# Performance work log

Hardware: AMD Instinct MI355X
Metric: run time of the kernel (lower is better)

## Reference

```python
"""One inference step (1 layer) of a hybrid decoder: parallel gated token mixers
(causal chunked spatial-gating MLP + short gated convolution), cross-attention into
256 memory tokens, squared-ReLU MLP, pre-RMSNorm, final RMSNorm.

Inputs:
  x_prompt    (BATCH, SEQ, D_MODEL)          new sequences, positions 0..SEQ-1
  x_sample    (DEC_BATCH, DEC_SEQ, D_MODEL)  new tokens at positions PAST_LEN..PAST_LEN+DEC_SEQ-1
  state_conv  (DEPTH, DEC_BATCH, CONV_W-1, B_WIDTH)          last 2 pre-conv rows (C * xin)
  cache_mem_k (DEPTH, DEC_BATCH, N_MEM, X_HEADS, X_HEAD_DIM) memory keys
  cache_mem_v (DEPTH, DEC_BATCH, N_MEM, X_HEADS, X_HEAD_DIM) memory values
  mem_prompt  (BATCH, N_MEM, D_MODEL)        memory tokens of the prompt group
  followed by the learned weights (leading DEPTH axis).

Returns the tuple
  (y_prompt      (BATCH, SEQ, D_MODEL),
   y_sample      (DEC_BATCH, DEC_SEQ, D_MODEL),
   mem_k_prompt  (DEPTH, BATCH, N_MEM, X_HEADS, X_HEAD_DIM),
   mem_v_prompt  (DEPTH, BATCH, N_MEM, X_HEADS, X_HEAD_DIM),
   conv_prompt   (DEPTH, BATCH, CONV_W-1, B_WIDTH),
   conv_sample   (DEPTH, DEC_BATCH, CONV_W-1, B_WIDTH),
   chunk_v_sample(DEPTH, DEC_BATCH, DEC_SEQ, A_WIDTH))
"""
import jax, jax.numpy as jnp
from jax import lax
import numpy as np

D_MODEL = 2048
BATCH = 4
SEQ = 2048
DEPTH = 1
DEC_BATCH = 128
DEC_SEQ = 8

CHUNK = 128
A_WIDTH = 1024
A_GROUPS = 4
A_GROUP_DIM = A_WIDTH // A_GROUPS
B_WIDTH = 1024
CONV_W = 3
N_MEM = 256
X_HEADS = 4
X_HEAD_DIM = D_MODEL // X_HEADS
D_FF = 4 * D_MODEL
EPS = 1e-6
IN_WIDTHS = (A_WIDTH, A_WIDTH, B_WIDTH, B_WIDTH, B_WIDTH, D_MODEL, D_MODEL)
IN_WIDTH = sum(IN_WIDTHS)
IN_SPLITS = tuple(int(s) for s in np.cumsum(IN_WIDTHS)[:-1])


def rmsnorm(x, g):
    xf = x.astype(jnp.float32)
    r = lax.rsqrt(jnp.mean(xf * xf, axis=-1, keepdims=True) + EPS)
    return (xf * r).astype(x.dtype) * g


def layernorm(x, g, b):
    xf = x.astype(jnp.float32)
    mu = jnp.mean(xf, axis=-1, keepdims=True)
    var = jnp.mean(jnp.square(xf - mu), axis=-1, keepdims=True)
    return ((xf - mu) * lax.rsqrt(var + EPS)).astype(x.dtype) * g + b


def chunk_spatial_gate(u, v, w_s, b_s):
    """u * (tril(W_s) v + b) within chunks of CHUNK positions.
    u, v: (N, T, A_WIDTH); T is a multiple of CHUNK, or T < CHUNK (first rows of a new chunk).
    w_s: (A_GROUPS, CHUNK, CHUNK); b_s: (A_GROUPS, CHUNK)."""
    n, t, _ = v.shape
    L = CHUNK if t % CHUNK == 0 else t
    nc = t // L
    mask = jnp.tril(jnp.ones((L, L), dtype=bool))
    ws = jnp.where(mask, w_s[:, :L, :L], 0).astype(v.dtype)
    vc = v.reshape(n, nc, L, A_GROUPS, A_GROUP_DIM)
    z = jnp.einsum("gts,bcsgd->bctgd", ws, vc) + b_s[:, :L].T[None, None, :, :, None]
    return u * z.reshape(n, t, A_WIDTH)


def causal_dwconv(p, prev, w):
    """Depthwise causal conv of width CONV_W. p: (N, T, W); prev: (N, CONV_W-1, W); w: (CONV_W, W)."""
    t = p.shape[1]
    xp = jnp.concatenate([prev, p], axis=1)
    y = sum(w[k] * xp[:, k:k + t] for k in range(CONV_W))
    return y, xp[:, t:]


def mem_kv(mem, g_mem, w_k, w_v):
    n = mem.shape[0]
    mn = rmsnorm(mem, g_mem)
    k = (mn @ w_k).reshape(n, N_MEM, X_HEADS, X_HEAD_DIM)
    v = (mn @ w_v).reshape(n, N_MEM, X_HEADS, X_HEAD_DIM)
    return k, v


def cross_attn(hn, k, v, w_q, w_xo):
    n, t, _ = hn.shape
    q = (hn @ w_q).reshape(n, t, X_HEADS, X_HEAD_DIM)
    s = jnp.einsum("bthd,bmhd->bhtm", q, k).astype(jnp.float32) * (X_HEAD_DIM ** -0.5)
    p = jax.nn.softmax(s, axis=-1).astype(v.dtype)
    o = jnp.einsum("bhtm,bmhd->bthd", p, v).reshape(n, t, D_MODEL)
    return o @ w_xo


def layer(x, conv_prev, k_mem, v_mem, norm_mix_g, w_in, ln_v_g, ln_v_b, w_spatial, b_spatial,
          conv_w, w_branch_a, w_branch_b, w_mix_out, norm_x_g, w_q, w_x_out, norm_mlp_g, w_up, w_down):
    xn = rmsnorm(x, norm_mix_g)
    u, v, bg, cg, xin, ga, gb = jnp.split(xn @ w_in, IN_SPLITS, axis=-1)
    v = layernorm(v, ln_v_g, ln_v_b)
    y_a = chunk_spatial_gate(u, v, w_spatial, b_spatial)
    conv, conv_state = causal_dwconv(cg * xin, conv_prev, conv_w)
    y_b = bg * conv
    merged = jax.nn.sigmoid(ga) * (y_a @ w_branch_a) + jax.nn.sigmoid(gb) * (y_b @ w_branch_b)
    h = x + merged @ w_mix_out
    h = h + cross_attn(rmsnorm(h, norm_x_g), k_mem, v_mem, w_q, w_x_out)
    h = h + jnp.square(jax.nn.relu(rmsnorm(h, norm_mlp_g) @ w_up)) @ w_down
    return h, v, conv_state


def setup_inputs(seed: int = 0) -> dict:
    key = jax.random.key(seed)
    ks = jax.random.split(key, 32)
    f32 = jnp.float32

    def nrm(k, shape, scale=1.0):
        return jax.random.normal(k, shape, f32) * scale

    def gain(k, shape):
        return 1.0 + 0.1 * jax.random.normal(k, shape, f32)

    return {
        "x_prompt": nrm(ks[0], (BATCH, SEQ, D_MODEL)),
        "x_sample": nrm(ks[1], (DEC_BATCH, DEC_SEQ, D_MODEL)),
        "state_conv": nrm(ks[2], (DEPTH, DEC_BATCH, CONV_W - 1, B_WIDTH)),
        "cache_mem_k": nrm(ks[3], (DEPTH, DEC_BATCH, N_MEM, X_HEADS, X_HEAD_DIM)),
        "cache_mem_v": nrm(ks[4], (DEPTH, DEC_BATCH, N_MEM, X_HEADS, X_HEAD_DIM)),
        "mem_prompt": nrm(ks[5], (BATCH, N_MEM, D_MODEL)),
        "norm_mix_g": gain(ks[6], (DEPTH, D_MODEL)),
        "w_in": nrm(ks[7], (DEPTH, D_MODEL, IN_WIDTH), D_MODEL ** -0.5),
        "ln_v_g": gain(ks[8], (DEPTH, A_WIDTH)),
        "ln_v_b": nrm(ks[9], (DEPTH, A_WIDTH), 0.02),
        "w_spatial": nrm(ks[10], (DEPTH, A_GROUPS, CHUNK, CHUNK), CHUNK ** -0.5),
        "b_spatial": gain(ks[11], (DEPTH, A_GROUPS, CHUNK)),
        "conv_w": nrm(ks[12], (DEPTH, CONV_W, B_WIDTH), CONV_W ** -0.5),
        "w_branch_a": nrm(ks[13], (DEPTH, A_WIDTH, D_MODEL), A_WIDTH ** -0.5),
        "w_branch_b": nrm(ks[14], (DEPTH, B_WIDTH, D_MODEL), B_WIDTH ** -0.5),
        "w_mix_out": nrm(ks[15], (DEPTH, D_MODEL, D_MODEL), D_MODEL ** -0.5),
        "norm_x_g": gain(ks[16], (DEPTH, D_MODEL)),
        "norm_mem_g": gain(ks[17], (DEPTH, D_MODEL)),
        "w_q": nrm(ks[18], (DEPTH, D_MODEL, D_MODEL), D_MODEL ** -0.5),
        "w_k": nrm(ks[19], (DEPTH, D_MODEL, D_MODEL), D_MODEL ** -0.5),
        "w_v": nrm(ks[20], (DEPTH, D_MODEL, D_MODEL), D_MODEL ** -0.5),
        "w_x_out": nrm(ks[21], (DEPTH, D_MODEL, D_MODEL), D_MODEL ** -0.5),
        "norm_mlp_g": gain(ks[22], (DEPTH, D_MODEL)),
        "w_up": nrm(ks[23], (DEPTH, D_MODEL, D_FF), D_MODEL ** -0.5),
        "w_down": nrm(ks[24], (DEPTH, D_FF, D_MODEL), D_FF ** -0.5),
        "norm_final_g": gain(ks[25], (D_MODEL,)),
    }


def reference(x_prompt, x_sample, state_conv, cache_mem_k, cache_mem_v, mem_prompt,
              norm_mix_g, w_in, ln_v_g, ln_v_b, w_spatial, b_spatial, conv_w,
              w_branch_a, w_branch_b, w_mix_out, norm_x_g, norm_mem_g, w_q, w_k, w_v,
              w_x_out, norm_mlp_g, w_up, w_down, norm_final_g):
    hp, hs = x_prompt, x_sample
    mem_k_list, mem_v_list, conv_p_list, conv_s_list, chunk_v_list = [], [], [], [], []
    for l in range(DEPTH):
        lp = (norm_mix_g[l], w_in[l], ln_v_g[l], ln_v_b[l], w_spatial[l], b_spatial[l], conv_w[l],
              w_branch_a[l], w_branch_b[l], w_mix_out[l], norm_x_g[l], w_q[l], w_x_out[l],
              norm_mlp_g[l], w_up[l], w_down[l])
        k_p, v_p = mem_kv(mem_prompt, norm_mem_g[l], w_k[l], w_v[l])
        zero_prev = jnp.zeros((hp.shape[0], CONV_W - 1, B_WIDTH), hp.dtype)
        hp, _, conv_p = layer(hp, zero_prev, k_p, v_p, *lp)
        hs, v_s, conv_s = layer(hs, state_conv[l], cache_mem_k[l], cache_mem_v[l], *lp)
        mem_k_list.append(k_p)
        mem_v_list.append(v_p)
        conv_p_list.append(conv_p)
        conv_s_list.append(conv_s)
        chunk_v_list.append(v_s)
    y_prompt = rmsnorm(hp, norm_final_g)
    y_sample = rmsnorm(hs, norm_final_g)
    mem_k_prompt = jnp.stack(mem_k_list, axis=0)
    mem_v_prompt = jnp.stack(mem_v_list, axis=0)
    conv_prompt = jnp.stack(conv_p_list, axis=0)
    conv_sample = jnp.stack(conv_s_list, axis=0)
    chunk_v_sample = jnp.stack(chunk_v_list, axis=0)
    return (y_prompt, y_sample, mem_k_prompt, mem_v_prompt, conv_prompt, conv_sample, chunk_v_sample)
```

## Files before the change

kernel.hip:

```cpp
#include <hip/hip_runtime.h>
#include <hip/hip_cooperative_groups.h>
#include <cstdio>
#include <cstdint>
namespace cg = cooperative_groups;

#define LAS __attribute__((address_space(3)))
typedef unsigned short bf16_t;
typedef short bf16x8 __attribute__((ext_vector_type(8)));
typedef float f32x4 __attribute__((ext_vector_type(4)));
typedef float f32x2 __attribute__((ext_vector_type(2)));
typedef unsigned u32x4 __attribute__((ext_vector_type(4)));
typedef unsigned u32x2 __attribute__((ext_vector_type(2)));

constexpr int DM = 2048, MP = 8192, MS = 1024, MT = MP + MS  ;
constexpr int NIN = 9216, FF = 8192, NMEM = 256, XH = 4, XD = 512;
constexpr int C_U = 0, C_V = 1024, C_BG = 2048, C_CG = 3072, C_XIN = 4096, C_GA = 5120, C_GB = 7168;
constexpr float EPS = 1e-6f, QSCALE = 0.04419417382415922f  ;
constexpr size_t O_Y = 0, O_MK = 18874368, O_MV = 20971520, O_CP = 23068672, O_CS = 23076864, O_CV = 23339008;
constexpr size_t MiB = 1u << 20;
constexpr size_t WS_CTL = 0, CTL_BYTES = 1 * MiB;
constexpr size_t WS_WIN = 2 * MiB;
constexpr size_t WS_WA = 54 * MiB, WS_WB = 58 * MiB;
constexpr size_t WS_WMIX = 62 * MiB, WS_WQ = 70 * MiB, WS_WXO = 78 * MiB;
constexpr size_t WS_WUP = 86 * MiB;
// ... 102 lines not shown
        for (int t = 0; t < nt; t += 2) {
            const bool last = (t == nt - 2);
            const char* a1 = cA + (size_t)(t + 1) * kstep;
            const char* a2 = last ? nA : cA + (size_t)(t + 2) * kstep; const char* b2 = last ? nB : cB + (size_t)(t + 2) * kstep;
            const char* a3 = a2 + kstep; const char* b3 = b2 + kstep;
            if constexpr (Epi::MIDK) { if (t == (nt >> 1)) E.mid(acc, cur, wr, wc, fr, fq); }
            PG8_LDB(B0, 0, 0); PG8_LDB(B1, 0, 1); PG8_SCHED; PG8_LDA(At, 0, 0); PG8_STAGE(PG8_SA(1, 1), a1 + hstepA, voffA);
            PG8_WAIT_V(8); PG8_WAIT_L(0); PG8_BAR; PG8_MMA(0, 0, At, B0); PG8_MMA(0, 1, At, B1); PG8_BAR; PG8_SCHED;
            PG8_LDA(At, 0, 1); PG8_STAGE(PG8_SB(0, 0), b2, voffB); PG8_STAGE(PG8_SB(0, 1), b2 + hstepB, voffB); PG8_STAGE(PG8_SA(0, 0), a2, voffA);
            PG8_WAIT_V(8); PG8_WAIT_L(0); PG8_BAR; PG8_MMA(1, 0, At, B0); PG8_MMA(1, 1, At, B1); PG8_BAR; PG8_SCHED;
            PG8_LDB(B0, 1, 0); PG8_LDB(B1, 1, 1); PG8_SCHED; PG8_LDA(At, 1, 0); PG8_STAGE(PG8_SA(0, 1), a2 + hstepA, voffA);
            PG8_WAIT_V(8); PG8_WAIT_L(0); PG8_BAR; PG8_MMA(0, 0, At, B0); PG8_MMA(0, 1, At, B1); PG8_BAR; PG8_SCHED;
            PG8_LDA(At, 1, 1); PG8_STAGE(PG8_SB(1, 0), b3, voffB); PG8_STAGE(PG8_SB(1, 1), b3 + hstepB, voffB); PG8_STAGE(PG8_SA(1, 0), a3, voffA);
            PG8_WAIT_V(8); PG8_WAIT_L(0); PG8_BAR; PG8_MMA(1, 0, At, B0); PG8_MMA(1, 1, At, B1); PG8_BAR; PG8_SCHED;
        }
        if constexpr (ALIGN_EPI) { if (wr == 0) PG8_BAR; }
        if constexpr (!Epi::AFTER_DRAIN) { int fr_ = fr, fq_ = fq; asm volatile("" : "+v"(fr_), "+v"(fq_)); E(acc, cur, wr, wc, fr_, fq_); }
        if (!has_next) break;
#pragma unroll
        for (int a = 0; a < 2; ++a)
#pragma unroll
            for (int b = 0; b < 2; ++b)
#pragma unroll
                for (int m = 0; m < 4; ++m)
#pragma unroll
                    for (int n = 0; n < 2; ++n) acc[a][b][m][n] = (f32x4){0.f, 0.f, 0.f, 0.f};
        cur = nxt; cA = nA; cB = nB; ++ui;
        if constexpr (ALIGN_EPI) { if (wr == 1) PG8_BAR; }
    }
    PG8_WAIT_V(0);
    if constexpr (!ALIGN_EPI) { if (wr == 0) PG8_BAR; }
    PG8_BAR;
    if constexpr (Epi::AFTER_DRAIN) { E.fused(acc, cur, wr, wc, fr, fq, lds, wid, lane); }
#undef PG8_SA
#undef PG8_SB
#undef PG8_STAGE
#undef PG8_LDA
#undef PG8_LDB
#undef PG8_MMA
#undef PG8_WAIT_V
#undef PG8_WAIT_L
#undef PG8_BAR
#undef PG8_SCHED
}

struct SchedRect {
    const char* A; const char* B; size_t atile, btile; int nM, nN, G, c, NT;
    __device__ __forceinline__ bool next(int i, Unit& u) const {
        const int L = i * G + c; if (L >= nM * nN) return false;
        int pm, pn; rect_order(L, nM, nN, pm, pn);
        u.A = A + (size_t)pm * atile; u.B = B + (size_t)pn * btile; u.orow = pm * BM; u.ocol = pn * BM; u.aux = 0; u.nkt = NT; return true;
    }
};
struct SchedIn {
    const char* A; const char* B; int G, c;
    __device__ __forceinline__ bool next(int i, Unit& u) const {
        const int L = i * G + c; if (L >= 1296 + 64) return false;
        int pm, pn;
        if (L < 1296) { rect_order(L, 36, 36, pm, pn); u.orow = pm * BM; u.ocol = pn * BM; u.aux = 0; }
        else { const int l = L - 1296; pm = 36 + (l & 3); pn = 36 + (l >> 2); u.orow = (pm - 36) * BM; u.ocol = (pn - 36) * BM; u.aux = 1; }
        u.A = A + (size_t)pm * (BM * DM * 2); u.B = B + (size_t)pn * (BM * DM * 2); u.nkt = DM / BK; return true;
    }
};
struct SchedSp {
    const char* WSP; const char* VT; int G, c;
    __device__ __forceinline__ bool next(int i, Unit& u) const {
        const int L = i * G + c; if (L >= 256) return false;
        const int chunk = L >> 2, p = (L >> 1) & 1, gi = L & 1, g = 2 * p + gi;
        u.A = WSP + (size_t)p * (256 * 128 * 2); u.B = VT + ((size_t)chunk * 1024 + g * 256) * 128 * 2; u.orow = chunk * 128; u.ocol = g * 256; u.aux = gi; u.nkt = 2; return true;
    }
};
struct SchedS {
    const char* Q; const char* KP; int G, c;
    __device__ __forceinline__ bool next(int i, Unit& u) const {
        const int L = i * G + c; if (L >= 128 || i > 0) return false;
        const int b = L >> 5, h = (L >> 3) & 3, p = L & 7;
        u.A = Q + ((size_t)(b * 2048 + p * 256) * DM + h * XD) * 2; u.B = KP + ((size_t)(b * 256) * DM + h * XD) * 2;
        u.orow = (b * 4 + h) * 2048 + p * 256; u.ocol = 0; u.aux = 0; u.nkt = XD / BK; return true;
    }
};
struct SchedO {
    const char* PS; const char* VPT; int G, c;
    __device__ __forceinline__ bool next(int i, Unit& u) const {
        const int L = i * G + c; if (L >= 256) return false;
        const int b = L >> 6, h = (L >> 4) & 3, p = (L >> 1) & 7, pn = L & 1;
        u.A = PS + ((size_t)((b * 4 + h) * 2048 + p * 256) * 256) * 2; u.B = VPT + ((size_t)(b * 2048 + h * XD + pn * 256) * 256) * 2;
        u.orow = b * 2048 + p * 256; u.ocol = h * XD + pn * 256; u.aux = 0; u.nkt = 4; return true;
    }
};


struct SchedTail {
    const char* A; const char* B; size_t atile, btile; int NT, G, c; bool tail;
    __device__ __forceinline__ bool next(int i, Unit& u) const {
        if (!tail) { const int L = i * G + c; if (L >= 288) return false; int pm, pn; rect_order(L, 36, 8, pm, pn);
            u.A = A + (size_t)pm * atile; u.B = B + (size_t)pn * btile; u.orow = pm * BM; u.ocol = pn * BM; u.aux = 0; u.nkt = NT; return true; }
        const int vcu = (c & 7) * 32 + (c >> 3);
        if (i == 0) { const int pm = vcu >> 3, pn = vcu & 7; u.A = A + (size_t)pm * atile; u.B = B + (size_t)pn * btile; u.orow = pm * BM; u.ocol = pn * BM; u.aux = 0; u.nkt = NT; return true; }
        if (i == 1) { const int t = vcu >> 3, s = vcu & 7, pm = 32 + (t >> 3), pn = t & 7, nk = NT >> 3;
            u.A = A + (size_t)pm * atile + (size_t)(s * nk) * (BK * 2); u.B = B + (size_t)pn * btile + (size_t)(s * nk) * (BK * 2);
            u.orow = (t >> 3) * BM; u.ocol = pn * BM; u.aux = 1 + s; u.nkt = nk; return true; }
        return false;
    }
};
#define EPI_ROWS_BEGIN _Pragma("unroll") for (int ai = 0; ai < 2; ++ai) _Pragma("unroll") for (int m = 0; m < 4; ++m) { const int rl = ai * HALF + wr * 64 + m * 16 + fr;
#define EPI_ROWS_END }

struct EpiIn {
    static constexpr bool PERM = true, AFTER_DRAIN = false, MIDK = false;
    bf16_t* P1; float* memk; float* memv; bf16_t* KP; bf16_t* VPT;
    __device__ __forceinline__ void operator()(const f32x4 (&acc)[2][2][4][2], const Unit& u, int wr, int wc, int fr, int fq) const {
        const int cl0 = wc * 32 + 8 * fq;
        if (u.aux == 0) {
            const bool gate = u.ocol >= C_GA;
            EPI_ROWS_BEGIN
                bf16_t* rowp = P1 + (size_t)(u.orow + rl) * NIN + u.ocol + cl0;
#pragma unroll
                for (int bj = 0; bj < 2; ++bj) { f32x4 v0 = acc[ai][bj][m][0], v1 = acc[ai][bj][m][1];
                    if (gate) {
                        const f32x4 g0 = acc[ai][1][m][0], g1 = acc[ai][1][m][1];
#pragma unroll
                        for (int e = 0; e < 4; ++e) { const float sb0 = sigmoidf_(g0[e]), sb1 = sigmoidf_(g1[e]);
                            if (bj == 0) { v0[e] = sigmoidf_(v0[e]) * __builtin_amdgcn_rcpf(fmaxf(sb0, 1e-30f)); v1[e] = sigmoidf_(v1[e]) * __builtin_amdgcn_rcpf(fmaxf(sb1, 1e-30f)); }
                            else { v0[e] = fmaxf(sb0, 1e-30f); v1[e] = fmaxf(sb1, 1e-30f); } } }
                    u32x4 w; w.x = cvt_pk_bf16(v0[0], v0[1]); w.y = cvt_pk_bf16(v0[2], v0[3]); w.z = cvt_pk_bf16(v1[0], v1[1]); w.w = cvt_pk_bf16(v1[2], v1[3]);
                    *(u32x4*)(rowp + bj * HALF) = w; }
            EPI_ROWS_END
        } else {
            const bool isV = u.ocol >= DM; const int cb = u.ocol - (isV ? DM : 0) + cl0;
            float* fo = isV ? memv : memk;
            EPI_ROWS_BEGIN
                const int row = u.orow + rl;
#pragma unroll
                for (int bj = 0; bj < 2; ++bj) { const f32x4 v0 = acc[ai][bj][m][0], v1 = acc[ai][bj][m][1]; const int col = cb + bj * HALF;
                    *(f32x4*)(fo + (size_t)row * DM + col) = v0; *(f32x4*)(fo + (size_t)row * DM + col + 4) = v1;
                    u32x4 w; w.x = cvt_pk_bf16(v0[0], v0[1]); w.y = cvt_pk_bf16(v0[2], v0[3]); w.z = cvt_pk_bf16(v1[0], v1[1]); w.w = cvt_pk_bf16(v1[2], v1[3]);
                    if (!isV) { *(u32x4*)(KP + (size_t)row * DM + col) = w; }
                    else { bf16_t* vp = VPT + ((size_t)(row >> 8) * DM + col) * 256 + (row & 255);
                        vp[0 * 256] = (bf16_t)(w.x & 0xffff); vp[1 * 256] = (bf16_t)(w.x >> 16); vp[2 * 256] = (bf16_t)(w.y & 0xffff); vp[3 * 256] = (bf16_t)(w.y >> 16);
                        vp[4 * 256] = (bf16_t)(w.z & 0xffff); vp[5 * 256] = (bf16_t)(w.z >> 16); vp[6 * 256] = (bf16_t)(w.w & 0xffff); vp[7 * 256] = (bf16_t)(w.w >> 16); } }
            EPI_ROWS_END
        }
    }
};
struct EpiSp {
    static constexpr bool PERM = true, AFTER_DRAIN = false, MIDK = false;
    const bf16_t* P1; const float* bsp; bf16_t* YA;
    __device__ __forceinline__ void operator()(const f32x4 (&acc)[2][2][4][2], const Unit& u, int wr, int wc, int fr, int fq) const {
        const int g = u.ocol >> 8, cl0 = wc * 32 + 8 * fq;
#pragma unroll
        for (int ai = 0; ai < 2; ++ai) if (ai == u.aux) {
#pragma unroll
            for (int m = 0; m < 4; ++m) { const int t = wr * 64 + m * 16 + fr; const int row = u.orow + t; const float bs = bsp[g * 128 + t];
#pragma unroll
                for (int bj = 0; bj < 2; ++bj) { const int col = u.ocol + bj * HALF + cl0;
                    const u32x4 uw = *(const u32x4*)(P1 + (size_t)row * NIN + C_U + col); float uf[8]; unpack8(uw, uf);
                    const f32x4 v0 = acc[ai][bj][m][0], v1 = acc[ai][bj][m][1];
                    u32x4 w; w.x = cvt_pk_bf16(uf[0] * (v0[0] + bs), uf[1] * (v0[1] + bs)); w.y = cvt_pk_bf16(uf[2] * (v0[2] + bs), uf[3] * (v0[3] + bs));
                    w.z = cvt_pk_bf16(uf[4] * (v1[0] + bs), uf[5] * (v1[1] + bs)); w.w = cvt_pk_bf16(uf[6] * (v1[2] + bs), uf[7] * (v1[3] + bs));
                    *(u32x4*)(YA + (size_t)row * DM + col) = w; } }
        }
    }
};
struct EpiMerged {
    static constexpr bool PERM = true, AFTER_DRAIN = false, MIDK = true;
    const bf16_t* P1; bf16_t* MRG;
    __device__ __forceinline__ void mid(f32x4 (&acc)[2][2][4][2], const Unit& u, int wr, int wc, int fr, int fq) const {
        asm volatile("" : "+v"(fr), "+v"(fq));
        const bf16_t* pb = P1 + (size_t)(u.orow + wr * 64 + fr) * NIN + C_GA + (u.ocol >> 7) * 256 + wc * 32 + 8 * fq;
#pragma unroll
        for (int ai = 0; ai < 2; ++ai) {
            u32x4 r[4][2];
#pragma unroll
            for (int m = 0; m < 4; ++m)
#pragma unroll
                for (int bj = 0; bj < 2; ++bj) r[m][bj] = *(const u32x4*)(pb + (size_t)(ai * HALF + m * 16) * NIN + bj * 256);
#pragma unroll
            for (int m = 0; m < 4; ++m)
#pragma unroll
                for (int bj = 0; bj < 2; ++bj) { float f[8]; unpack8(r[m][bj], f);
#pragma unroll
                    for (int e = 0; e < 4; ++e) { acc[ai][bj][m][0][e] *= f[e]; acc[ai][bj][m][1][e] *= f[4 + e]; } }
            asm volatile("" ::: "memory");
        }
    }
    __device__ __forceinline__ void operator()(const f32x4 (&acc)[2][2][4][2], const Unit& u, int wr, int wc, int fr, int fq) const {
        const int cl0 = wc * 32 + 8 * fq;
        const bf16_t* pb = P1 + (size_t)(u.orow + wr * 64 + fr) * NIN + C_GA + (u.ocol >> 7) * 256 + 128 + cl0;
        EPI_ROWS_BEGIN
            const int row = u.orow + rl;
#pragma unroll
            for (int bj = 0; bj < 2; ++bj) { const int col = u.ocol + bj * HALF + cl0;
                float sb[8]; unpack8(*(const u32x4*)(pb + (size_t)(ai * HALF + m * 16) * NIN + bj * 256), sb);
                const f32x4 v0 = acc[ai][bj][m][0], v1 = acc[ai][bj][m][1];
                u32x4 w; w.x = cvt_pk_bf16(v0[0] * sb[0], v0[1] * sb[1]); w.y = cvt_pk_bf16(v0[2] * sb[2], v0[3] * sb[3]); w.z = cvt_pk_bf16(v1[0] * sb[4], v1[1] * sb[5]); w.w = cvt_pk_bf16(v1[2] * sb[6], v1[3] * sb[7]);
                *(u32x4*)(MRG + (size_t)row * DM + col) = w; }
        EPI_ROWS_END
    }
};
struct EpiRes {
    static constexpr bool PERM = false, AFTER_DRAIN = false, MIDK = false;
    const float* resA; const float* resB; int split; float* out;
    __device__ __forceinline__ void operator()(const f32x4 (&acc)[2][2][4][2], const Unit& u, int wr, int wc, int fr, int fq) const {
        const float* rbase = (u.orow < split) ? resA + (size_t)u.orow * DM : resB + (size_t)(u.orow - split) * DM;
        float* obase = out + (size_t)u.orow * DM;
        EPI_ROWS_BEGIN
#pragma unroll
            for (int bj = 0; bj < 2; ++bj)
#pragma unroll
                for (int n = 0; n < 2; ++n) { const size_t off = (size_t)rl * DM + u.ocol + bj * HALF + wc * 32 + 16 * n + 4 * fq;
                    const f32x4 r = *(const f32x4*)(rbase + off); *(f32x4*)(obase + off) = r + acc[ai][bj][m][n]; }
        EPI_ROWS_END
    }
};
template <int MODE  > struct EpiBf {
    static constexpr bool PERM = true, AFTER_DRAIN = false, MIDK = false;
    bf16_t* O; int ldc; float scale;
    __device__ __forceinline__ void operator()(const f32x4 (&acc)[2][2][4][2], const Unit& u, int wr, int wc, int fr, int fq) const {
        const int cl0 = wc * 32 + 8 * fq;
        EPI_ROWS_BEGIN
            bf16_t* rowp = O + (size_t)(u.orow + rl) * ldc + u.ocol + cl0;
#pragma unroll
            for (int bj = 0; bj < 2; ++bj) { f32x4 v0 = acc[ai][bj][m][0], v1 = acc[ai][bj][m][1];
                if (MODE == 0) { v0 = v0 * scale; v1 = v1 * scale; }
                else {
#pragma unroll
                    for (int e = 0; e < 4; ++e) { const float a = fmaxf(v0[e], 0.f), b = fmaxf(v1[e], 0.f); v0[e] = a * a; v1[e] = b * b; } }
                u32x4 w; w.x = cvt_pk_bf16(v0[0], v0[1]); w.y = cvt_pk_bf16(v0[2], v0[3]); w.z = cvt_pk_bf16(v1[0], v1[1]); w.w = cvt_pk_bf16(v1[2], v1[3]);
                *(u32x4*)(rowp + bj * HALF) = w; }
        EPI_ROWS_END
    }
};
struct EpiSoftmax {
    static constexpr bool PERM = true, AFTER_DRAIN = true, MIDK = false;
    bf16_t* PS;
    __device__ __forceinline__ void fused(f32x4 (&acc)[2][2][4][2], const Unit& u, int wr, int wc, int fr, int fq, LAS unsigned char* lds, int wid, int lane) const {
        LAS f32x2* X = (LAS f32x2*)lds;
        float mxl[2][4];
        EPI_ROWS_BEGIN
            float mx = -3.0e38f;
#pragma unroll
            for (int bj = 0; bj < 2; ++bj)
#pragma unroll
                for (int n = 0; n < 2; ++n) { const f32x4 v = acc[ai][bj][m][n]; mx = fmaxf(mx, fmaxf(fmaxf(v[0], v[1]), fmaxf(v[2], v[3]))); }
            mx = fmaxf(mx, __shfl_xor(mx, 16)); mx = fmaxf(mx, __shfl_xor(mx, 32));
            float s = 0.f;
#pragma unroll
            for (int bj = 0; bj < 2; ++bj)
#pragma unroll
                for (int n = 0; n < 2; ++n) { f32x4 v = acc[ai][bj][m][n];
#pragma unroll
                    for (int e = 0; e < 4; ++e) { v[e] = __expf(v[e] - mx); s += v[e]; }
                    acc[ai][bj][m][n] = v; }
            s += __shfl_xor(s, 16); s += __shfl_xor(s, 32);
            mxl[ai][m] = mx;
            if (fq == 0) X[rl * 4 + wc] = (f32x2){mx, s};
        EPI_ROWS_END
        LDS_WAIT(); __builtin_amdgcn_s_barrier(); asm volatile("" ::: "memory");
        const int cl0 = wc * 32 + 8 * fq;
        EPI_ROWS_BEGIN
            const f32x2 a = X[rl * 4 + 0], b = X[rl * 4 + 1], c = X[rl * 4 + 2], d = X[rl * 4 + 3];
            const float M = fmaxf(fmaxf(a.x, b.x), fmaxf(c.x, d.x));
            const float L = a.y * __expf(a.x - M) + b.y * __expf(b.x - M) + c.y * __expf(c.x - M) + d.y * __expf(d.x - M);
            const float f = __expf(mxl[ai][m] - M) / L;
            bf16_t* rowp = PS + (size_t)(u.orow + rl) * 256 + cl0;
#pragma unroll
            for (int bj = 0; bj < 2; ++bj) { const f32x4 v0 = acc[ai][bj][m][0] * f, v1 = acc[ai][bj][m][1] * f;
                u32x4 w; w.x = cvt_pk_bf16(v0[0], v0[1]); w.y = cvt_pk_bf16(v0[2], v0[3]); w.z = cvt_pk_bf16(v1[0], v1[1]); w.w = cvt_pk_bf16(v1[2], v1[3]);
                *(u32x4*)(rowp + bj * HALF) = w; }
        EPI_ROWS_END
        LDS_WAIT(); __builtin_amdgcn_s_barrier(); asm volatile("" ::: "memory");
    }
};

template <class Base> struct EpiTail {
    static constexpr bool PERM = Base::PERM, AFTER_DRAIN = false, MIDK = false;
    Base base; bf16_t* part;
    __device__ __forceinline__ void operator()(const f32x4 (&acc)[2][2][4][2], const Unit& u, int wr, int wc, int fr, int fq) const {
        if (u.aux == 0) { base(acc, u, wr, wc, fr, fq); return; }
        bf16_t* pb = part + (size_t)(u.aux - 1) * (MS * DM) + (size_t)u.orow * DM + u.ocol;
        EPI_ROWS_BEGIN
#pragma unroll
            for (int bj = 0; bj < 2; ++bj) {
                if (PERM) { const f32x4 v0 = acc[ai][bj][m][0], v1 = acc[ai][bj][m][1];
                    u32x4 w; w.x = cvt_pk_bf16(v0[0], v0[1]); w.y = cvt_pk_bf16(v0[2], v0[3]); w.z = cvt_pk_bf16(v1[0], v1[1]); w.w = cvt_pk_bf16(v1[2], v1[3]);
                    *(u32x4*)(pb + (size_t)rl * DM + bj * HALF + wc * 32 + 8 * fq) = w; }
                else {
#pragma unroll
                    for (int n = 0; n < 2; ++n) { const f32x4 v = acc[ai][bj][m][n]; u32x2 w; w.x = cvt_pk_bf16(v[0], v[1]); w.y = cvt_pk_bf16(v[2], v[3]);
                        *(u32x2*)(pb + (size_t)rl * DM + bj * HALF + wc * 32 + 16 * n + 4 * fq) = w; } }
            }
        EPI_ROWS_END
    }
};
// ... 307 lines not shown
                u32x4 w; w.x = (unsigned)h[0] | ((unsigned)h[1] << 16); w.y = (unsigned)h[2] | ((unsigned)h[3] << 16); w.z = (unsigned)h[4] | ((unsigned)h[5] << 16); w.w = (unsigned)h[6] | ((unsigned)h[7] << 16);
                *(u32x4*)(VT + ((size_t)chunk * 1024 + g * 256 + c) * 128 + 8 * sb) = w;
            }
            __syncthreads();
        }
    }
}

__device__ __forceinline__ void sample_attn_unit(Frame& F, int unit, bool tail) {
    const int b = unit >> 2, h = unit & 3, lane = F.lane, wave = F.wave, r16 = lane & 15, kq = lane >> 4;
    const float* Kb = IN(3) + ((size_t)b * NMEM * XH + h) * XD;
    const float* Vb = IN(4) + ((size_t)b * NMEM * XH + h) * XD;
    const bf16_t* Qb = WSP(bf16_t, WS_Q) + (size_t)(MP + b * 8) * DM + h * XD;
    LAS bf16_t* sP = (LAS bf16_t*)F.lds;
    LAS float* sSt = (LAS float*)(F.lds + 16 * 528);
    LAS bf16_t* sQ = (LAS bf16_t*)(F.lds + 9472);
    if (tail) {
        const int t = F.tid >> 6, d0 = (F.tid & 63) * 8;
        const bf16_t* pp = WSP(bf16_t, WS_PART) + (size_t)(b * 8 + t) * DM + h * XD + d0;
        f32x4 a0 = {0.f, 0.f, 0.f, 0.f}, a1 = {0.f, 0.f, 0.f, 0.f};
#pragma unroll
        for (int s = 0; s < 8; ++s) { float f[8]; unpack8(*(const u32x4*)(pp + (size_t)s * (MS * DM)), f); a0 = a0 + (f32x4){f[0], f[1], f[2], f[3]}; a1 = a1 + (f32x4){f[4], f[5], f[6], f[7]}; }
        a0 = a0 * QSCALE; a1 = a1 * QSCALE;
        *(LAS bf16x8*)(sQ + t * 520 + d0) = pack8(a0, a1);
        __syncthreads();
    }
    f32x4 s0 = {0.f, 0.f, 0.f, 0.f}, s1 = {0.f, 0.f, 0.f, 0.f};
    const float* k0p = Kb + (size_t)(32 * wave + r16) * (XH * XD) + kq * 8;
    const float* k1p = k0p + (size_t)16 * (XH * XD);
    const bf16_t* qp = Qb + (size_t)(r16 & 7) * DM + kq * 8;
#pragma unroll 4
    for (int ds = 0; ds < 16; ++ds) {
        const f32x4 a0 = *(const f32x4*)(k0p + ds * 32), a1 = *(const f32x4*)(k0p + ds * 32 + 4);
        const f32x4 c0 = *(const f32x4*)(k1p + ds * 32), c1 = *(const f32x4*)(k1p + ds * 32 + 4);
        u32x4 qw = tail ? *(const LAS u32x4*)(sQ + (r16 & 7) * 520 + kq * 8 + ds * 32) : *(const u32x4*)(qp + ds * 32); if (r16 >= 8) qw = (u32x4){0u, 0u, 0u, 0u};
        const bf16x8 qf = __builtin_bit_cast(bf16x8, qw);
        s0 = __builtin_amdgcn_mfma_f32_16x16x32_bf16(pack8(a0, a1), qf, s0, 0, 0, 0);
        s1 = __builtin_amdgcn_mfma_f32_16x16x32_bf16(pack8(c0, c1), qf, s1, 0, 0, 0);
    }
    float mx = fmaxf(fmaxf(fmaxf(s0[0], s0[1]), fmaxf(s0[2], s0[3])), fmaxf(fmaxf(s1[0], s1[1]), fmaxf(s1[2], s1[3])));
    mx = fmaxf(mx, __shfl_xor(mx, 16)); mx = fmaxf(mx, __shfl_xor(mx, 32));
    float sm = 0.f;
#pragma unroll
    for (int j = 0; j < 4; ++j) { s0[j] = __expf(s0[j] - mx); s1[j] = __expf(s1[j] - mx); sm += s0[j] + s1[j]; }
    sm += __shfl_xor(sm, 16); sm += __shfl_xor(sm, 32);
    if (kq == 0) { sSt[(wave * 16 + r16) * 2] = mx; sSt[(wave * 16 + r16) * 2 + 1] = sm; }
    __syncthreads();
    float M = -3.0e38f;
#pragma unroll
    for (int w2 = 0; w2 < 8; ++w2) M = fmaxf(M, sSt[(w2 * 16 + r16) * 2]);
    float L = 0.f;
#pragma unroll
    for (int w2 = 0; w2 < 8; ++w2) L += sSt[(w2 * 16 + r16) * 2 + 1] * __expf(sSt[(w2 * 16 + r16) * 2] - M);
    const float f = __expf(mx - M) / L;
    { u32x2 w; w.x = cvt_pk_bf16(s0[0] * f, s0[1] * f); w.y = cvt_pk_bf16(s0[2] * f, s0[3] * f); *(LAS u32x2*)(sP + r16 * 264 + 32 * wave + 4 * kq) = w;
      w.x = cvt_pk_bf16(s1[0] * f, s1[1] * f); w.y = cvt_pk_bf16(s1[2] * f, s1[3] * f); *(LAS u32x2*)(sP + r16 * 264 + 32 * wave + 16 + 4 * kq) = w; }
    __syncthreads();
    f32x4 o[4];
#pragma unroll
    for (int c = 0; c < 4; ++c) o[c] = (f32x4){0.f, 0.f, 0.f, 0.f};
    const float* vp = Vb + (size_t)(kq * 8) * (XH * XD) + 64 * wave + 4 * r16;
#pragma unroll 2
    for (int ms = 0; ms < 8; ++ms) {
        const bf16x8 pf = *(const LAS bf16x8*)(sP + r16 * 264 + ms * 32 + kq * 8);
        f32x4 x[8];
#pragma unroll
        for (int j = 0; j < 8; ++j) x[j] = *(const f32x4*)(vp + (size_t)(ms * 32 + j) * (XH * XD));
#pragma unroll
        for (int c = 0; c < 4; ++c) {
            const bf16x8 a = pack8((f32x4){x[0][c], x[1][c], x[2][c], x[3][c]}, (f32x4){x[4][c], x[5][c], x[6][c], x[7][c]});
            o[c] = __builtin_amdgcn_mfma_f32_16x16x32_bf16(a, pf, o[c], 0, 0, 0);
        }
    }
    if (r16 < 8) {
        bf16_t* op = WSP(bf16_t, WS_O) + (size_t)(MP + b * 8 + r16) * DM + h * XD + 64 * wave + 16 * kq;
        u32x4 w0, w1;
        w0.x = cvt_pk_bf16(o[0][0], o[1][0]); w0.y = cvt_pk_bf16(o[2][0], o[3][0]); w0.z = cvt_pk_bf16(o[0][1], o[1][1]); w0.w = cvt_pk_bf16(o[2][1], o[3][1]);
        w1.x = cvt_pk_bf16(o[0][2], o[1][2]); w1.y = cvt_pk_bf16(o[2][2], o[3][2]); w1.z = cvt_pk_bf16(o[0][3], o[1][3]); w1.w = cvt_pk_bf16(o[2][3], o[3][3]);
        *(u32x4*)op = w0; *(u32x4*)(op + 8) = w1;
    }
    __syncthreads();
}

template <bool OUT_F32> __device__ __forceinline__ void phase_rms(Frame& F, const float* src, const float* g, void* dst, const bf16_t* part, const float* sbase, float* hout) {
    const int gw = F.bx * NWAVES + F.wave, NGW = F.G * NWAVES, lane = F.lane;
    for (int mm = gw; mm < MT; mm += 2 * NGW) {
      const int m2 = mm + NGW; const bool reg0 = (mm < MP || part == nullptr), reg1 = (m2 < MT) && (m2 < MP || part == nullptr);
      if (reg0 && reg1) { rms_rows2<OUT_F32>(src + (size_t)mm * DM, g, OUT_F32 ? (void*)((float*)dst + (size_t)mm * DM) : (void*)((bf16_t*)dst + (size_t)mm * DM),
                                              src + (size_t)m2 * DM, g, OUT_F32 ? (void*)((float*)dst + (size_t)m2 * DM) : (void*)((bf16_t*)dst + (size_t)m2 * DM), lane); continue; }
      for (int m = mm; m <= m2 && m < MT; m += NGW) {
        void* orow = OUT_F32 ? (void*)((float*)dst + (size_t)m * DM) : (void*)((bf16_t*)dst + (size_t)m * DM);
        if (m < MP || part == nullptr) { rms_row<OUT_F32>(src + (size_t)m * DM, g, orow, lane); continue; }
        const int ms = m - MP;
        const f32x4* xr = (const f32x4*)(sbase + (size_t)ms * DM) + lane; f32x4 v[8]; float ss = 0.f;
#pragma unroll
        for (int j = 0; j < 8; ++j) v[j] = xr[64 * j];
#pragma unroll
        for (int s = 0; s < 8; ++s) { const u32x2* pr = (const u32x2*)(part + (size_t)s * (MS * DM) + (size_t)ms * DM) + lane;
#pragma unroll
            for (int j = 0; j < 8; ++j) { const u32x2 w = pr[64 * j]; v[j] = v[j] + (f32x4){bf_lo(w.x), bf_hi(w.x), bf_lo(w.y), bf_hi(w.y)}; } }
#pragma unroll
        for (int j = 0; j < 8; ++j) { ss += (v[j].x * v[j].x + v[j].y * v[j].y) + (v[j].z * v[j].z + v[j].w * v[j].w); if (hout) ((f32x4*)(hout + (size_t)ms * DM))[lane + 64 * j] = v[j]; }
        const float r = rsqrtf(wave_sum(ss) * (1.f / DM) + EPS);
        const f32x4* gr = (const f32x4*)g + lane;
#pragma unroll
        for (int j = 0; j < 8; ++j) { const f32x4 gg = gr[64 * j]; const f32x4 o = v[j] * r * gg;
            if (OUT_F32) ((f32x4*)orow)[lane + 64 * j] = o;
            else { u32x2 w; w.x = cvt_pk_bf16(o.x, o.y); w.y = cvt_pk_bf16(o.z, o.w); ((u32x2*)orow)[lane + 64 * j] = w; } }
      }
    }
}

__global__ void __launch_bounds__(NWAVES * 64, 2) fwd_megakernel(Args args) {
    extern __shared__ __attribute__((aligned(16))) unsigned char lds_raw[];
    cg::grid_group grid = cg::this_grid();
    Frame F;
    F.lds = (LAS unsigned char*)lds_raw;
    F.tid = threadIdx.x; F.lane = F.tid & 63; F.wave = __builtin_amdgcn_readfirstlane(F.tid >> 6);
    F.G = gridDim.x; F.bx = blockIdx.x;
    F.out = args.out; F.ws = args.ws;
    volatile LAS unsigned* MISC = (volatile LAS unsigned*)(F.lds + 131072 + 320);
    if (F.tid < 32) MISC[F.tid] = 0u;
    __syncthreads();
    XcdBarrier xbar = xcd_barrier_post((unsigned*)(F.ws + WS_CTL) + 4096, MISC + 8);
#define SEAM0() do { grid.sync(); int t_ = threadIdx.x; asm volatile("" : "+v"(t_)); F.tid = t_; F.lane = t_ & 63; } while (0)
#define SEAM() do { xcd_barrier(xbar); int t_ = threadIdx.x; asm volatile("" : "+v"(t_)); F.tid = t_; F.lane = t_ & 63; { unsigned char* w_ = F.ws; float* o_ = F.out; asm volatile("" : "+s"(w_), "+s"(o_)); F.ws = w_; F.out = o_; } } while (0)
#ifndef PHASE_MASK
#define PHASE_MASK 0xffffffffu
#endif
#define PH(k) ((PHASE_MASK >> (k)) & 1u)
    using namespace pg8;
    const char* XN = (const char*)(F.ws + WS_XN);
    const bool tail = (F.G == 256);

    if (PH(0)) phase_prologue(F);
    SEAM0();
    if (PH(1)) {
        SchedIn S{XN, (const char*)(F.ws + WS_WIN), F.G, F.bx};
        EpiIn E{WSP(bf16_t, WS_P1), F.out + O_MK, F.out + O_MV, WSP(bf16_t, WS_KP), WSP(bf16_t, WS_VPT)};
        gemm_phase<EpiIn, SchedIn, true>(F.lds, DM, DM, S, E);
        convert_fill(F, CV_A1, CV_B1, 1296 + 64);
    }
    SEAM();
    if (PH(2)) phase_mixprep(F);
    SEAM();
    if (PH(3)) {
        SchedSp S{(const char*)(F.ws + WS_WSP), (const char*)(F.ws + WS_VT), F.G, F.bx};
        EpiSp E{WSP(bf16_t, WS_P1), IN(11), WSP(bf16_t, WS_YA)};
        gemm_phase<EpiSp, SchedSp, true>(F.lds, 128, 128, S, E);
    }
    SEAM();
    if (PH(4)) {
        SchedRect S{(const char*)(F.ws + WS_YA), (const char*)(F.ws + WS_WA), (size_t)BM * DM * 2, (size_t)BM * DM * 2, 36, 8, F.G, F.bx, 32};
        EpiMerged E{WSP(bf16_t, WS_P1), WSP(bf16_t, WS_MRG)};
        gemm_phase<EpiMerged, SchedRect, true>(F.lds, DM, DM, S, E);
        convert_fill(F, CV_B1, CV_C1, 288);
    }
    SEAM();
    if (PH(6)) {
        SchedTail S{(const char*)(F.ws + WS_MRG), (const char*)(F.ws + WS_WMIX), (size_t)BM * DM * 2, (size_t)BM * DM * 2, 32, F.G, F.bx, tail};
        EpiTail<EpiRes> E{{IN(0), IN(1), MP, WSP(float, WS_H1)}, WSP(bf16_t, WS_PART)};
        gemm_phase<EpiTail<EpiRes>, SchedTail, true>(F.lds, DM, DM, S, E);
    }
    SEAM();
    phase_rms<false>(F, WSP(float, WS_H1), IN(16), WSP(bf16_t, WS_XN), tail ? WSP(bf16_t, WS_PART) : nullptr, IN(1), WSP(float, WS_H1) + (size_t)MP * DM);
    SEAM();
    if (PH(7)) {
        SchedTail S{XN, (const char*)(F.ws + WS_WQ), (size_t)BM * DM * 2, (size_t)BM * DM * 2, 32, F.G, F.bx, tail};
        EpiTail<EpiBf<0>> E{{WSP(bf16_t, WS_Q), DM, QSCALE}, WSP(bf16_t, WS_PART)};
        gemm_phase<EpiTail<EpiBf<0>>, SchedTail, true>(F.lds, DM, DM, S, E);
    }
    SEAM();
    if (PH(8)) {
        SchedS S{(const char*)(F.ws + WS_Q), (const char*)(F.ws + WS_KP), F.G, F.bx};
        EpiSoftmax E{WSP(bf16_t, WS_PS)};
        gemm_phase<EpiSoftmax, SchedS, false>(F.lds, DM, DM, S, E);
        __syncthreads();
        for (int un = F.bx; un < 512; un += F.G) sample_attn_unit(F, un, tail);
    }
    SEAM();
    if (PH(9)) {
        SchedO S{(const char*)(F.ws + WS_PS), (const char*)(F.ws + WS_VPT), F.G, F.bx};
        EpiBf<0> E{WSP(bf16_t, WS_O), DM, 1.0f};
        gemm_phase<EpiBf<0>, SchedO, true>(F.lds, 256, 256, S, E);
    }
    SEAM();
    if (PH(10)) {
        SchedTail S{(const char*)(F.ws + WS_O), (const char*)(F.ws + WS_WXO), (size_t)BM * DM * 2, (size_t)BM * DM * 2, 32, F.G, F.bx, tail};
        EpiTail<EpiRes> E{{WSP(float, WS_H1), WSP(float, WS_H1), 1 << 30, WSP(float, WS_H2)}, WSP(bf16_t, WS_PART)};
        gemm_phase<EpiTail<EpiRes>, SchedTail, true>(F.lds, DM, DM, S, E);
    }
    SEAM();
    phase_rms<false>(F, WSP(float, WS_H2), IN(22), WSP(bf16_t, WS_XN), tail ? WSP(bf16_t, WS_PART) : nullptr, WSP(float, WS_H1) + (size_t)MP * DM, WSP(float, WS_H2) + (size_t)MP * DM);
    SEAM();
    if (PH(11)) {
        SchedRect S{XN, (const char*)(F.ws + WS_WUP), (size_t)BM * DM * 2, (size_t)BM * DM * 2, 36, 32, F.G, F.bx, 32};
        EpiBf<1> E{WSP(bf16_t, WS_UP), FF, 1.0f};
        gemm_phase<EpiBf<1>, SchedRect, true>(F.lds, DM, DM, S, E);
        convert_fill(F, CV_C1, CV_D1, 36 * 32);
    }
    SEAM();
    if (PH(12)) {
        SchedTail S{(const char*)(F.ws + WS_UP), (const char*)(F.ws + WS_WDN), (size_t)BM * FF * 2, (size_t)BM * FF * 2, 128, F.G, F.bx, tail};
        EpiTail<EpiRes> E{{WSP(float, WS_H2), WSP(float, WS_H2), 1 << 30, WSP(float, WS_H2)}, WSP(bf16_t, WS_PART)};
        gemm_phase<EpiTail<EpiRes>, SchedTail, true>(F.lds, FF, FF, S, E);
    }
    SEAM();
    phase_rms<true>(F, WSP(float, WS_H2), IN(25), F.out + O_Y, tail ? WSP(bf16_t, WS_PART) : nullptr, WSP(float, WS_H2) + (size_t)MP * DM, nullptr);
}

extern "C" void kernel_launch(void* const* d_in, const int* in_sizes, int n_in, void* d_out, int out_size, void* d_ws, size_t ws_size, hipStream_t stream) {
    static int grid = 0;
    if (grid == 0) {
        if (n_in != 26 || ws_size < WS_END) { fprintf(stderr, "kernel_launch: unexpected n_in %d / ws_size %zu\n", n_in, ws_size); grid = -1; return; }
        int dev = 0, cus = 0, per_cu = 0;
        hipGetDevice(&dev);
        hipDeviceGetAttribute(&cus, hipDeviceAttributeMultiprocessorCount, dev);
        if (hipFuncSetAttribute((const void*)fwd_megakernel, hipFuncAttributeMaxDynamicSharedMemorySize, LDS_BYTES) != hipSuccess) { fprintf(stderr, "kernel_launch: hipFuncSetAttribute failed\n"); grid = -1; return; }
        if (hipOccupancyMaxActiveBlocksPerMultiprocessor(&per_cu, (const void*)fwd_megakernel, NWAVES * 64, LDS_BYTES) != hipSuccess || per_cu < 1) { fprintf(stderr, "kernel_launch: occupancy query says %d\n", per_cu); per_cu = 1; }
        (void)hipGetLastError();
        grid = cus;
        if (grid < 128) { fprintf(stderr, "kernel_launch: needs >= 128 CUs\n"); grid = -1; return; }
    }
    if (grid < 0) return;
    if (hipMemsetAsync((char*)d_ws + WS_CTL, 0, 65536, stream) != hipSuccess) { fprintf(stderr, "kernel_launch: memset failed\n"); return; }
    Args a{};
    for (int i = 0; i < 26; ++i) a.in[i] = (const float*)d_in[i];
    a.out = (float*)d_out; a.ws = (unsigned char*)d_ws;
    void* kargs[] = {&a};
    hipError_t e = hipLaunchCooperativeKernel((const void*)fwd_megakernel, dim3(grid), dim3(NWAVES * 64), kargs, LDS_BYTES, stream);
    if (e != hipSuccess) fprintf(stderr, "kernel_launch: cooperative launch failed: %s (grid %d)\n", hipGetErrorString(e), grid);
}
```

Before: 1.609 ms.

## Store residual stream in bf16, merge attention phases, dynamic sample-attn queue

The residual hidden states H1/H2 move from fp32 to bf16, with residual epilogues and RMSNorm phases rewritten to read and write bf16. This roughly halves the residual traffic but rounds the residual stream to bf16 at each step. The attention score and PV GEMMs are merged into one phase using a block-local schedule, with a local barrier replacing a grid-wide seam. Sample attention units are now claimed through a global atomic work queue instead of a static stride. One seam after mixprep is also replaced with a block-local barrier.

```diff
diff --git a/kernel.hip b/kernel.hip
--- a/kernel.hip
+++ b/kernel.hip
@@ -208,13 +208,12 @@
 struct SchedO {
     const char* PS; const char* VPT; int G, c;
     __device__ __forceinline__ bool next(int i, Unit& u) const {
-        const int L = i * G + c; if (L >= 256) return false;
-        const int b = L >> 6, h = (L >> 4) & 3, p = (L >> 1) & 7, pn = L & 1;
+        if (c >= 128 || i >= 2) return false;
+        const int b = c >> 5, h = (c >> 3) & 3, p = c & 7, pn = i;
         u.A = PS + ((size_t)((b * 4 + h) * 2048 + p * 256) * 256) * 2; u.B = VPT + ((size_t)(b * 2048 + h * XD + pn * 256) * 256) * 2;
         u.orow = b * 2048 + p * 256; u.ocol = h * XD + pn * 256; u.aux = 0; u.nkt = 4; return true;
     }
 };
-
 
 struct SchedTail {
     const char* A; const char* B; size_t atile, btile; int NT, G, c; bool tail;
@@ -324,18 +323,21 @@
         EPI_ROWS_END
     }
 };
-struct EpiRes {
-    static constexpr bool PERM = false, AFTER_DRAIN = false, MIDK = false;
-    const float* resA; const float* resB; int split; float* out;
+template <bool RES_F32> struct EpiRes {
+    static constexpr bool PERM = true, AFTER_DRAIN = false, MIDK = false;
+    const float* resA; const float* resB; int split; const bf16_t* resH; bf16_t* out;
     __device__ __forceinline__ void operator()(const f32x4 (&acc)[2][2][4][2], const Unit& u, int wr, int wc, int fr, int fq) const {
         const float* rbase = (u.orow < split) ? resA + (size_t)u.orow * DM : resB + (size_t)(u.orow - split) * DM;
-        float* obase = out + (size_t)u.orow * DM;
+        const int cl0 = wc * 32 + 8 * fq;
         EPI_ROWS_BEGIN
 #pragma unroll
-            for (int bj = 0; bj < 2; ++bj)
-#pragma unroll
-                for (int n = 0; n < 2; ++n) { const size_t off = (size_t)rl * DM + u.ocol + bj * HALF + wc * 32 + 16 * n + 4 * fq;
-                    const f32x4 r = *(const f32x4*)(rbase + off); *(f32x4*)(obase + off) = r + acc[ai][bj][m][n]; }
+            for (int bj = 0; bj < 2; ++bj) { const size_t off = (size_t)rl * DM + u.ocol + bj * HALF + cl0;
+                f32x4 r0, r1;
+                if (RES_F32) { r0 = *(const f32x4*)(rbase + off); r1 = *(const f32x4*)(rbase + off + 4); }
+                else { float f[8]; unpack8(*(const u32x4*)(resH + (size_t)u.orow * DM + off), f); r0 = (f32x4){f[0], f[1], f[2], f[3]}; r1 = (f32x4){f[4], f[5], f[6], f[7]}; }
+                const f32x4 v0 = r0 + acc[ai][bj][m][0], v1 = r1 + acc[ai][bj][m][1];
+                u32x4 w; w.x = cvt_pk_bf16(v0[0], v0[1]); w.y = cvt_pk_bf16(v0[2], v0[3]); w.z = cvt_pk_bf16(v1[0], v1[1]); w.w = cvt_pk_bf16(v1[2], v1[3]);
+                *(u32x4*)(out + (size_t)u.orow * DM + off) = w; }
         EPI_ROWS_END
     }
 };
@@ -809,31 +811,62 @@
     __syncthreads();
 }
 
-template <bool OUT_F32> __device__ __forceinline__ void phase_rms(Frame& F, const float* src, const float* g, void* dst, const bf16_t* part, const float* sbase, float* hout) {
+template <bool OUT_F32> __device__ __forceinline__ void rms_store(const float (&v)[4][8], float r, const float* g, void* orow, int lane) {
+#pragma unroll
+    for (int j = 0; j < 4; ++j) { const int c = 8 * lane + 512 * j; const f32x4 g0 = *(const f32x4*)(g + c), g1 = *(const f32x4*)(g + c + 4);
+        const f32x4 a = (f32x4){v[j][0], v[j][1], v[j][2], v[j][3]} * r * g0, b = (f32x4){v[j][4], v[j][5], v[j][6], v[j][7]} * r * g1;
+        if (OUT_F32) { *(f32x4*)((float*)orow + c) = a; *(f32x4*)((float*)orow + c + 4) = b; }
+        else { u32x4 w; w.x = cvt_pk_bf16(a.x, a.y); w.y = cvt_pk_bf16(a.z, a.w); w.z = cvt_pk_bf16(b.x, b.y); w.w = cvt_pk_bf16(b.z, b.w); *(u32x4*)((bf16_t*)orow + c) = w; } }
+}
+template <bool OUT_F32> __device__ __forceinline__ void phase_rms(Frame& F, const bf16_t* src, const float* g, void* dst, const bf16_t* part, const float* sbaseF, const bf16_t* sbaseH, bf16_t* hout) {
     const int gw = F.bx * NWAVES + F.wave, NGW = F.G * NWAVES, lane = F.lane;
     for (int mm = gw; mm < MT; mm += 2 * NGW) {
       const int m2 = mm + NGW; const bool reg0 = (mm < MP || part == nullptr), reg1 = (m2 < MT) && (m2 < MP || part == nullptr);
-      if (reg0 && reg1) { rms_rows2<OUT_F32>(src + (size_t)mm * DM, g, OUT_F32 ? (void*)((float*)dst + (size_t)mm * DM) : (void*)((bf16_t*)dst + (size_t)mm * DM),
-                                              src + (size_t)m2 * DM, g, OUT_F32 ? (void*)((float*)dst + (size_t)m2 * DM) : (void*)((bf16_t*)dst + (size_t)m2 * DM), lane); continue; }
+      if (reg0 && reg1) {
+        float v0[4][8], v1[4][8]; float s0 = 0.f, s1 = 0.f;
+#pragma unroll
+        for (int j = 0; j < 4; ++j) { unpack8(*(const u32x4*)(src + (size_t)mm * DM + 8 * lane + 512 * j), v0[j]); unpack8(*(const u32x4*)(src + (size_t)m2 * DM + 8 * lane + 512 * j), v1[j]); }
+#pragma unroll
+        for (int j = 0; j < 4; ++j)
+#pragma unroll
+            for (int e = 0; e < 8; ++e) { s0 += v0[j][e] * v0[j][e]; s1 += v1[j][e] * v1[j][e]; }
+#pragma unroll
+        for (int o = 1; o < 64; o <<= 1) { s0 += __shfl_xor(s0, o); s1 += __shfl_xor(s1, o); }
+        rms_store<OUT_F32>(v0, rsqrtf(s0 * (1.f / DM) + EPS), g, OUT_F32 ? (void*)((float*)dst + (size_t)mm * DM) : (void*)((bf16_t*)dst + (size_t)mm * DM), lane);
+        rms_store<OUT_F32>(v1, rsqrtf(s1 * (1.f / DM) + EPS), g, OUT_F32 ? (void*)((float*)dst + (size_t)m2 * DM) : (void*)((bf16_t*)dst + (size_t)m2 * DM), lane);
+        continue;
+      }
       for (int m = mm; m <= m2 && m < MT; m += NGW) {
         void* orow = OUT_F32 ? (void*)((float*)dst + (size_t)m * DM) : (void*)((bf16_t*)dst + (size_t)m * DM);
-        if (m < MP || part == nullptr) { rms_row<OUT_F32>(src + (size_t)m * DM, g, orow, lane); continue; }
-        const int ms = m - MP;
-        const f32x4* xr = (const f32x4*)(sbase + (size_t)ms * DM) + lane; f32x4 v[8]; float ss = 0.f;
-#pragma unroll
-        for (int j = 0; j < 8; ++j) v[j] = xr[64 * j];
-#pragma unroll
-        for (int s = 0; s < 8; ++s) { const u32x2* pr = (const u32x2*)(part + (size_t)s * (MS * DM) + (size_t)ms * DM) + lane;
-#pragma unroll
-            for (int j = 0; j < 8; ++j) { const u32x2 w = pr[64 * j]; v[j] = v[j] + (f32x4){bf_lo(w.x), bf_hi(w.x), bf_lo(w.y), bf_hi(w.y)}; } }
-#pragma unroll
-        for (int j = 0; j < 8; ++j) { ss += (v[j].x * v[j].x + v[j].y * v[j].y) + (v[j].z * v[j].z + v[j].w * v[j].w); if (hout) ((f32x4*)(hout + (size_t)ms * DM))[lane + 64 * j] = v[j]; }
-        const float r = rsqrtf(wave_sum(ss) * (1.f / DM) + EPS);
-        const f32x4* gr = (const f32x4*)g + lane;
-#pragma unroll
-        for (int j = 0; j < 8; ++j) { const f32x4 gg = gr[64 * j]; const f32x4 o = v[j] * r * gg;
-            if (OUT_F32) ((f32x4*)orow)[lane + 64 * j] = o;
-            else { u32x2 w; w.x = cvt_pk_bf16(o.x, o.y); w.y = cvt_pk_bf16(o.z, o.w); ((u32x2*)orow)[lane + 64 * j] = w; } }
+        float v[4][8]; float ss = 0.f;
+        if (m < MP || part == nullptr) {
+#pragma unroll
+            for (int j = 0; j < 4; ++j) unpack8(*(const u32x4*)(src + (size_t)m * DM + 8 * lane + 512 * j), v[j]);
+        } else {
+            const int ms = m - MP;
+#pragma unroll
+            for (int j = 0; j < 4; ++j) { const int c = 8 * lane + 512 * j;
+                if (sbaseF) { const f32x4 a = *(const f32x4*)(sbaseF + (size_t)ms * DM + c), b = *(const f32x4*)(sbaseF + (size_t)ms * DM + c + 4);
+                    v[j][0] = a.x; v[j][1] = a.y; v[j][2] = a.z; v[j][3] = a.w; v[j][4] = b.x; v[j][5] = b.y; v[j][6] = b.z; v[j][7] = b.w; }
+                else unpack8(*(const u32x4*)(sbaseH + (size_t)ms * DM + c), v[j]); }
+#pragma unroll
+            for (int s = 0; s < 8; ++s)
+#pragma unroll
+                for (int j = 0; j < 4; ++j) { float f[8]; unpack8(*(const u32x4*)(part + (size_t)s * (MS * DM) + (size_t)ms * DM + 8 * lane + 512 * j), f);
+#pragma unroll
+                    for (int e = 0; e < 8; ++e) v[j][e] += f[e]; }
+            if (hout) {
+#pragma unroll
+                for (int j = 0; j < 4; ++j) { u32x4 w; w.x = cvt_pk_bf16(v[j][0], v[j][1]); w.y = cvt_pk_bf16(v[j][2], v[j][3]); w.z = cvt_pk_bf16(v[j][4], v[j][5]); w.w = cvt_pk_bf16(v[j][6], v[j][7]);
+                    *(u32x4*)(hout + (size_t)ms * DM + 8 * lane + 512 * j) = w;
+                    unpack8(w, v[j]); }
+            }
+        }
+#pragma unroll
+        for (int j = 0; j < 4; ++j)
+#pragma unroll
+            for (int e = 0; e < 8; ++e) ss += v[j][e] * v[j][e];
+        rms_store<OUT_F32>(v, rsqrtf(wave_sum(ss) * (1.f / DM) + EPS), g, orow, lane);
       }
     }
 }
@@ -870,7 +903,8 @@
     }
     SEAM();
     if (PH(2)) phase_mixprep(F);
-    SEAM();
+    asm volatile("s_waitcnt vmcnt(0)" ::: "memory"); __syncthreads();
+    { int t_ = threadIdx.x; asm volatile("" : "+v"(t_)); F.tid = t_; F.lane = t_ & 63; }
     if (PH(3)) {
         SchedSp S{(const char*)(F.ws + WS_WSP), (const char*)(F.ws + WS_VT), F.G, F.bx};
         EpiSp E{WSP(bf16_t, WS_P1), IN(11), WSP(bf16_t, WS_YA)};
@@ -886,11 +920,11 @@
     SEAM();
     if (PH(6)) {
         SchedTail S{(const char*)(F.ws + WS_MRG), (const char*)(F.ws + WS_WMIX), (size_t)BM * DM * 2, (size_t)BM * DM * 2, 32, F.G, F.bx, tail};
-        EpiTail<EpiRes> E{{IN(0), IN(1), MP, WSP(float, WS_H1)}, WSP(bf16_t, WS_PART)};
-        gemm_phase<EpiTail<EpiRes>, SchedTail, true>(F.lds, DM, DM, S, E);
+        EpiTail<EpiRes<true>> E{{IN(0), IN(1), MP, nullptr, WSP(bf16_t, WS_H1)}, WSP(bf16_t, WS_PART)};
+        gemm_phase<EpiTail<EpiRes<true>>, SchedTail, true>(F.lds, DM, DM, S, E);
     }
     SEAM();
-    phase_rms<false>(F, WSP(float, WS_H1), IN(16), WSP(bf16_t, WS_XN), tail ? WSP(bf16_t, WS_PART) : nullptr, IN(1), WSP(float, WS_H1) + (size_t)MP * DM);
+    phase_rms<false>(F, WSP(bf16_t, WS_H1), IN(16), WSP(bf16_t, WS_XN), tail ? WSP(bf16_t, WS_PART) : nullptr, IN(1), nullptr, WSP(bf16_t, WS_H1) + (size_t)MP * DM);
     SEAM();
     if (PH(7)) {
         SchedTail S{XN, (const char*)(F.ws + WS_WQ), (size_t)BM * DM * 2, (size_t)BM * DM * 2, 32, F.G, F.bx, tail};
@@ -899,26 +933,35 @@
     }
     SEAM();
     if (PH(8)) {
-        SchedS S{(const char*)(F.ws + WS_Q), (const char*)(F.ws + WS_KP), F.G, F.bx};
-        EpiSoftmax E{WSP(bf16_t, WS_PS)};
-        gemm_phase<EpiSoftmax, SchedS, false>(F.lds, DM, DM, S, E);
+        {
+            SchedS S{(const char*)(F.ws + WS_Q), (const char*)(F.ws + WS_KP), F.G, F.bx};
+            EpiSoftmax E{WSP(bf16_t, WS_PS)};
+            gemm_phase<EpiSoftmax, SchedS, false>(F.lds, DM, DM, S, E);
+        }
+        asm volatile("s_waitcnt vmcnt(0)" ::: "memory"); __syncthreads();
+        {
+            SchedO S{(const char*)(F.ws + WS_PS), (const char*)(F.ws + WS_VPT), F.G, F.bx};
+            EpiBf<0> E{WSP(bf16_t, WS_O), DM, 1.0f};
+            gemm_phase<EpiBf<0>, SchedO, true>(F.lds, 256, 256, S, E);
+        }
         __syncthreads();
-        for (int un = F.bx; un < 512; un += F.G) sample_attn_unit(F, un, tail);
-    }
-    SEAM();
-    if (PH(9)) {
-        SchedO S{(const char*)(F.ws + WS_PS), (const char*)(F.ws + WS_VPT), F.G, F.bx};
-        EpiBf<0> E{WSP(bf16_t, WS_O), DM, 1.0f};
-        gemm_phase<EpiBf<0>, SchedO, true>(F.lds, 256, 256, S, E);
+        unsigned* qhead = (unsigned*)(F.ws + WS_CTL) + 2048;
+        for (;;) {
+            if (F.tid == 0) MISC[16] = __hip_atomic_fetch_add(qhead, 1u, __ATOMIC_RELAXED, __HIP_MEMORY_SCOPE_AGENT);
+            __syncthreads();
+            const int un = (int)MISC[16];
+            if (un >= 512) break;
+            sample_attn_unit(F, un, tail);
+        }
     }
     SEAM();
     if (PH(10)) {
         SchedTail S{(const char*)(F.ws + WS_O), (const char*)(F.ws + WS_WXO), (size_t)BM * DM * 2, (size_t)BM * DM * 2, 32, F.G, F.bx, tail};
-        EpiTail<EpiRes> E{{WSP(float, WS_H1), WSP(float, WS_H1), 1 << 30, WSP(float, WS_H2)}, WSP(bf16_t, WS_PART)};
-        gemm_phase<EpiTail<EpiRes>, SchedTail, true>(F.lds, DM, DM, S, E);
+        EpiTail<EpiRes<false>> E{{nullptr, nullptr, 1 << 30, WSP(bf16_t, WS_H1), WSP(bf16_t, WS_H2)}, WSP(bf16_t, WS_PART)};
+        gemm_phase<EpiTail<EpiRes<false>>, SchedTail, true>(F.lds, DM, DM, S, E);
     }
     SEAM();
-    phase_rms<false>(F, WSP(float, WS_H2), IN(22), WSP(bf16_t, WS_XN), tail ? WSP(bf16_t, WS_PART) : nullptr, WSP(float, WS_H1) + (size_t)MP * DM, WSP(float, WS_H2) + (size_t)MP * DM);
+    phase_rms<false>(F, WSP(bf16_t, WS_H2), IN(22), WSP(bf16_t, WS_XN), tail ? WSP(bf16_t, WS_PART) : nullptr, nullptr, WSP(bf16_t, WS_H1) + (size_t)MP * DM, WSP(bf16_t, WS_H2) + (size_t)MP * DM);
     SEAM();
     if (PH(11)) {
         SchedRect S{XN, (const char*)(F.ws + WS_WUP), (size_t)BM * DM * 2, (size_t)BM * DM * 2, 36, 32, F.G, F.bx, 32};
@@ -929,11 +972,11 @@
     SEAM();
     if (PH(12)) {
         SchedTail S{(const char*)(F.ws + WS_UP), (const char*)(F.ws + WS_WDN), (size_t)BM * FF * 2, (size_t)BM * FF * 2, 128, F.G, F.bx, tail};
-        EpiTail<EpiRes> E{{WSP(float, WS_H2), WSP(float, WS_H2), 1 << 30, WSP(float, WS_H2)}, WSP(bf16_t, WS_PART)};
-        gemm_phase<EpiTail<EpiRes>, SchedTail, true>(F.lds, FF, FF, S, E);
+        EpiTail<EpiRes<false>> E{{nullptr, nullptr, 1 << 30, WSP(bf16_t, WS_H2), WSP(bf16_t, WS_H2)}, WSP(bf16_t, WS_PART)};
+        gemm_phase<EpiTail<EpiRes<false>>, SchedTail, true>(F.lds, FF, FF, S, E);
     }
     SEAM();
-    phase_rms<true>(F, WSP(float, WS_H2), IN(25), F.out + O_Y, tail ? WSP(bf16_t, WS_PART) : nullptr, WSP(float, WS_H2) + (size_t)MP * DM, nullptr);
+    phase_rms<true>(F, WSP(bf16_t, WS_H2), IN(25), F.out + O_Y, tail ? WSP(bf16_t, WS_PART) : nullptr, nullptr, WSP(bf16_t, WS_H2) + (size_t)MP * DM, nullptr);
 }
 
 extern "C" void kernel_launch(void* const* d_in, const int* in_sizes, int n_in, void* d_out, int out_size, void* d_ws, size_t ws_size, hipStream_t stream) {
```

Result: faster. 1.532 ms (-4.8%).
